# Kernel optimization log

Hardware: AMD Instinct MI355X
Metric: run time of the kernel (lower is better)

Reference implementation:

```python
"""One inference step of a hybrid streaming encoder trunk (DEPTH layers, Hymba-style parallel head groups).

Per layer (sandwich RMSNorm around every sub-layer, post-norm output added to the residual):
  h = RMSNorm_pre(x); z = h @ w_in  (ONE combined projection, columns partitioned:
      [q_A | k_A | v_A | forget_A | q_B | k_B | v_B])
  group A (8 heads x 64): forgetting attention (FoX), per-frame causal, logit += C[t]-C[s],
      C = cumsum log sigmoid(w_f.x + b_f); swept in 128-query blocks; no other positional code.
  group B (8 heads x 64): chunked attention over own chunk + previous 8 chunks (CHUNK=64) with a
      learned per-head relative-position bias indexed by clipped distance t-s.
  per-group RMSNorm on each head-group output, concat, ONE output projection w_out.
  x += RMSNorm_post(mix);  x += RMSNorm_post(SwiGLU(RMSNorm_pre(x))).

Inputs:
  x_prompt (BATCH, SEQ, D_MODEL)         first chunks of new streams, positions 0..SEQ-1
  x_sample (DEC_BATCH, DEC_SEQ, D_MODEL) next frames of running streams, positions PAST_LEN..
  cache_a_k, cache_a_v (DEPTH, DEC_BATCH, PAST_LEN, N_HEADS_A, HEAD_DIM)   FoX K/V rows
  cache_a_logf        (DEPTH, DEC_BATCH, PAST_LEN, N_HEADS_A)              FoX log-forget per row/head
  cache_b_k, cache_b_v (DEPTH, DEC_BATCH, min(8*CHUNK, PAST_LEN), N_HEADS_B, HEAD_DIM)  chunk-band K/V
  weights with a leading DEPTH axis.
Output tuple:
  y_prompt (BATCH, SEQ, D_MODEL), y_sample (DEC_BATCH, DEC_SEQ, D_MODEL),
  new_a_k_prompt, new_a_v_prompt (DEPTH, BATCH, SEQ, N_HEADS_A, HEAD_DIM), new_a_logf_prompt (DEPTH, BATCH, SEQ, N_HEADS_A),
  new_b_k_prompt, new_b_v_prompt (DEPTH, BATCH, min(8*CHUNK, SEQ), N_HEADS_B, HEAD_DIM),
  new_a_k_sample, new_a_v_sample (DEPTH, DEC_BATCH, DEC_SEQ, N_HEADS_A, HEAD_DIM), new_a_logf_sample (DEPTH, DEC_BATCH, DEC_SEQ, N_HEADS_A),
  new_b_k_sample, new_b_v_sample (DEPTH, DEC_BATCH, DEC_SEQ, N_HEADS_B, HEAD_DIM)
"""
import functools
import jax, jax.numpy as jnp
from jax import lax

D_MODEL = 1024
BATCH = 16
SEQ = 2048
DEPTH = 1
DEC_BATCH = 8
DEC_SEQ = 16
PAST_LEN = 1024

CHUNK = 64
HEAD_DIM = 64
N_HEADS_A = 8
N_HEADS_B = 8
WIDTH_A = N_HEADS_A * HEAD_DIM
WIDTH_B = N_HEADS_B * HEAD_DIM
MIX_WIDTH = WIDTH_A + WIDTH_B
Q_BLOCK = 128
LEFT_CHUNKS = 8
LEFT_REACH = LEFT_CHUNKS * CHUNK
BAND = LEFT_REACH + CHUNK
REL_CLIP = 128
D_FF = -(-(8 * D_MODEL) // (3 * 256)) * 256
D_IN = 3 * WIDTH_A + N_HEADS_A + 3 * WIDTH_B
EPS = 1e-6
SCALE = HEAD_DIM ** -0.5


def rmsnorm(x, g):
    xf = x.astype(jnp.float32)
    y = xf * lax.rsqrt(jnp.mean(xf * xf, axis=-1, keepdims=True) + EPS)
    return (y * g.astype(jnp.float32)).astype(x.dtype)


def project_in(h, w_in, b_forget):
    z = h @ w_in
    splits = [WIDTH_A, 2 * WIDTH_A, 3 * WIDTH_A, 3 * WIDTH_A + N_HEADS_A,
              3 * WIDTH_A + N_HEADS_A + WIDTH_B, 3 * WIDTH_A + N_HEADS_A + 2 * WIDTH_B]
    qa, ka, va, fa, qb, kb, vb = jnp.split(z, splits, axis=-1)
    heads = lambda t, n: t.reshape(t.shape[:-1] + (n, HEAD_DIM))
    logf = jax.nn.log_sigmoid((fa + b_forget).astype(jnp.float32))
    return (heads(qa, N_HEADS_A), heads(ka, N_HEADS_A), heads(va, N_HEADS_A), logf,
            heads(qb, N_HEADS_B), heads(kb, N_HEADS_B), heads(vb, N_HEADS_B))


def attend(q, k, v, bias, valid):
    s = jnp.einsum('bqhd,bkhd->bhqk', q, k).astype(jnp.float32) * SCALE + bias
    s = jnp.where(valid, s, -jnp.inf)
    p = jax.nn.softmax(s, axis=-1)
    return jnp.einsum('bhqk,bkhd->bqhd', p.astype(v.dtype), v)


def rel_bias_matrix(rel_bias, dist):
    idx = jnp.clip(dist, -REL_CLIP, REL_CLIP) + REL_CLIP
    return rel_bias[:, idx].astype(jnp.float32)


def fox_prompt(q, k, v, logf):
    b, s = q.shape[0], q.shape[1]
    nb = s // Q_BLOCK
    c = jnp.cumsum(logf, axis=1).transpose(0, 2, 1)
    q_blocks = q.reshape(b, nb, Q_BLOCK, N_HEADS_A, HEAD_DIM).transpose(1, 0, 2, 3, 4)
    c_blocks = c.reshape(b, N_HEADS_A, nb, Q_BLOCK).transpose(2, 0, 1, 3)
    spos = jnp.arange(s)

    def one_block(args):
        qb_, cq, blk = args
        tpos = blk * Q_BLOCK + jnp.arange(Q_BLOCK)
        bias = cq[..., :, None] - c[..., None, :]
        valid = spos[None, :] <= tpos[:, None]
        return attend(qb_, k, v, bias, valid)

    out = lax.map(one_block, (q_blocks, c_blocks, jnp.arange(nb)))
    return out.transpose(1, 0, 2, 3, 4).reshape(b, s, N_HEADS_A, HEAD_DIM)


def fox_sample(q, k, v, logf, cache_k, cache_v, cache_logf):
    p_len, t_len = cache_k.shape[1], q.shape[1]
    k_all = jnp.concatenate([cache_k, k], axis=1)
    v_all = jnp.concatenate([cache_v, v], axis=1)
    c = jnp.cumsum(jnp.concatenate([cache_logf.astype(jnp.float32), logf], axis=1), axis=1)
    c = c.transpose(0, 2, 1)
    bias = c[..., p_len:, None] - c[..., None, :]
    valid = jnp.arange(p_len + t_len)[None, :] <= (p_len + jnp.arange(t_len))[:, None]
    return attend(q, k_all, v_all, bias, valid)


def band_prompt(q, k, v, rel_bias):
    b, s = q.shape[0], q.shape[1]
    nc = s // CHUNK
    pad = ((0, 0), (LEFT_REACH, 0), (0, 0), (0, 0))
    kp, vp = jnp.pad(k, pad), jnp.pad(v, pad)
    i = jnp.arange(CHUNK)
    j = jnp.arange(BAND)
    bias = rel_bias_matrix(rel_bias, i[:, None] + LEFT_REACH - j[None, :])

    def one_chunk(ci):
        start = ci * CHUNK
        qc = lax.dynamic_slice_in_dim(q, start, CHUNK, axis=1)
        kband = lax.dynamic_slice_in_dim(kp, start, BAND, axis=1)
        vband = lax.dynamic_slice_in_dim(vp, start, BAND, axis=1)
        valid = (start + j - LEFT_REACH) >= 0
        return attend(qc, kband, vband, bias, valid[None, :])

    out = lax.map(one_chunk, jnp.arange(nc))
    return out.transpose(1, 0, 2, 3, 4).reshape(b, s, N_HEADS_B, HEAD_DIM)


def band_sample(q, k, v, rel_bias, cache_k, cache_v):
    l_len, t_len = cache_k.shape[1], q.shape[1]
    k_all = jnp.concatenate([cache_k, k], axis=1)
    v_all = jnp.concatenate([cache_v, v], axis=1)
    dist = jnp.arange(t_len)[:, None] + l_len - jnp.arange(l_len + t_len)[None, :]
    bias = rel_bias_matrix(rel_bias, dist)
    return attend(q, k_all, v_all, bias, True)


def trunk_layer(x, fox_fn, band_fn, norm_mix_pre, w_in, b_forget, gain_out_a, gain_out_b,
                w_out, norm_mix_post, norm_ffn_pre, w_gate, w_up, w_down, norm_ffn_post):
    h = rmsnorm(x, norm_mix_pre)
    qa, ka, va, logf, qb, kb, vb = project_in(h, w_in, b_forget)
    oa = fox_fn(qa, ka, va, logf)
    ob = band_fn(qb, kb, vb)
    oa = rmsnorm(oa.reshape(oa.shape[:-2] + (WIDTH_A,)), gain_out_a)
    ob = rmsnorm(ob.reshape(ob.shape[:-2] + (WIDTH_B,)), gain_out_b)
    mix = jnp.concatenate([oa, ob], axis=-1) @ w_out
    x = x + rmsnorm(mix, norm_mix_post)
    hf = rmsnorm(x, norm_ffn_pre)
    ff = (jax.nn.silu(hf @ w_gate) * (hf @ w_up)) @ w_down
    x = x + rmsnorm(ff, norm_ffn_post)
    return x, (ka, va, logf, kb, vb)


def setup_inputs(seed: int = 0) -> dict:
    key = jax.random.key(seed)
    ks = jax.random.split(key, 20)
    nrm = jax.random.normal
    f32 = jnp.float32
    b_len = min(LEFT_REACH, PAST_LEN)
    gain = lambda k, n: 1.0 + 0.05 * nrm(k, (DEPTH, n), f32)
    return {
        "x_prompt": nrm(ks[0], (BATCH, SEQ, D_MODEL), f32),
        "x_sample": nrm(ks[1], (DEC_BATCH, DEC_SEQ, D_MODEL), f32),
        "cache_a_k": nrm(ks[2], (DEPTH, DEC_BATCH, PAST_LEN, N_HEADS_A, HEAD_DIM), f32),
        "cache_a_v": nrm(ks[3], (DEPTH, DEC_BATCH, PAST_LEN, N_HEADS_A, HEAD_DIM), f32),
        "cache_a_logf": jax.nn.log_sigmoid(4.0 + nrm(ks[4], (DEPTH, DEC_BATCH, PAST_LEN, N_HEADS_A), f32)),
        "cache_b_k": nrm(ks[5], (DEPTH, DEC_BATCH, b_len, N_HEADS_B, HEAD_DIM), f32),
        "cache_b_v": nrm(ks[6], (DEPTH, DEC_BATCH, b_len, N_HEADS_B, HEAD_DIM), f32),
        "norm_mix_pre": gain(ks[7], D_MODEL),
        "w_in": nrm(ks[8], (DEPTH, D_MODEL, D_IN), f32) * D_MODEL ** -0.5,
        "b_forget": 4.0 + 0.5 * nrm(ks[9], (DEPTH, N_HEADS_A), f32),
        "rel_bias": 0.1 * nrm(ks[10], (DEPTH, N_HEADS_B, 2 * REL_CLIP + 1), f32),
        "gain_out_a": gain(ks[11], WIDTH_A),
        "gain_out_b": gain(ks[12], WIDTH_B),
        "w_out": nrm(ks[13], (DEPTH, MIX_WIDTH, D_MODEL), f32) * MIX_WIDTH ** -0.5,
        "norm_mix_post": gain(ks[14], D_MODEL),
        "norm_ffn_pre": gain(ks[15], D_MODEL),
        "w_gate": nrm(ks[16], (DEPTH, D_MODEL, D_FF), f32) * D_MODEL ** -0.5,
        "w_up": nrm(ks[17], (DEPTH, D_MODEL, D_FF), f32) * D_MODEL ** -0.5,
        "w_down": nrm(ks[18], (DEPTH, D_FF, D_MODEL), f32) * D_FF ** -0.5,
        "norm_ffn_post": gain(ks[19], D_MODEL),
    }


def reference(x_prompt, x_sample, cache_a_k, cache_a_v, cache_a_logf, cache_b_k, cache_b_v,
              norm_mix_pre, w_in, b_forget, rel_bias, gain_out_a, gain_out_b, w_out,
              norm_mix_post, norm_ffn_pre, w_gate, w_up, w_down, norm_ffn_post):
    xp, xs = x_prompt, x_sample
    keep = min(LEFT_REACH, x_prompt.shape[1])
    pa_k, pa_v, pa_f, pb_k, pb_v = [], [], [], [], []
    sa_k, sa_v, sa_f, sb_k, sb_v = [], [], [], [], []
    for l in range(DEPTH):
        weights = (norm_mix_pre[l], w_in[l], b_forget[l], gain_out_a[l], gain_out_b[l], w_out[l],
                   norm_mix_post[l], norm_ffn_pre[l], w_gate[l], w_up[l], w_down[l], norm_ffn_post[l])
        xp, (ka, va, lf, kb, vb) = trunk_layer(
            xp, fox_prompt, functools.partial(band_prompt, rel_bias=rel_bias[l]), *weights)
        pa_k.append(ka); pa_v.append(va); pa_f.append(lf)
        pb_k.append(kb[:, kb.shape[1] - keep:]); pb_v.append(vb[:, vb.shape[1] - keep:])
        xs, (ka, va, lf, kb, vb) = trunk_layer(
            xs,
            functools.partial(fox_sample, cache_k=cache_a_k[l], cache_v=cache_a_v[l], cache_logf=cache_a_logf[l]),
            functools.partial(band_sample, rel_bias=rel_bias[l], cache_k=cache_b_k[l], cache_v=cache_b_v[l]),
            *weights)
        sa_k.append(ka); sa_v.append(va); sa_f.append(lf); sb_k.append(kb); sb_v.append(vb)
    st = jnp.stack
    return (xp, xs, st(pa_k), st(pa_v), st(pa_f), st(pb_k), st(pb_v),
            st(sa_k), st(sa_v), st(sa_f), st(sb_k), st(sb_v))
```

## Files before the change

### kernel.hip

```cpp
#include <hip/hip_runtime.h>
#include <hip/hip_cooperative_groups.h>
#include <hip/hip_bf16.h>
#include <cstdio>
#include <cstdint>
#include <cmath>
namespace cg = cooperative_groups;

constexpr int DMODEL = 1024, NB = 16, SEQ = 2048, MP = NB * SEQ  , SBATCH = 8, STOK = 16, MS = SBATCH * STOK  ;
constexpr int MTOT = MP + MS  , MPAD = 33024  , PAST = 1024, BLEN = 512;
constexpr int DFF = 2816, DIN = 3080, NQKV = 3072, NGU = 2 * DFF;
constexpr float EPS = 1e-6f, LOG2E = 1.4426950408889634f;
constexpr float C2 = 0.125f * 1.4426950408889634f;
constexpr size_t O_Y = 0, O_AKP = 33685504, O_AVP = 50462720, O_LFP = 67239936, O_BKP = 67502080, O_BVP = 71696384,
                 O_AKS = 75890688, O_AVS = 75956224, O_LFS = 76021760, O_BKS = 76022784, O_BVS = 76088320, O_END = 76153856;
namespace pg8 {
#define PG8_LAS __attribute__((address_space(3)))
typedef unsigned short bf16_t;
typedef short bf16x8 __attribute__((ext_vector_type(8)));
typedef float f32x4 __attribute__((ext_vector_type(4)));
typedef unsigned u32x4 __attribute__((ext_vector_type(4)));
constexpr int BM = 256, BK = 64, HALF = 128, HTB = HALF * BK * 2  , STAGE_BYTES = 8 * HTB, NXCD = 8, WGM = 8;

__host__ __device__ __forceinline__ int lds_byte(int r, int c) { const int st = (r >> 4) * 2 + (c >> 5), rr = r & 15, cc = c & 31, ob = rr * 64 + cc * 2; return st * 1024 + (ob ^ (((ob >> 9) & 1) << 5)); }
__host__ __device__ __forceinline__ void stage_rc(int b, int& R, int& C) { const int st = b / 1024, sb = b % 1024, swz = sb ^ (((sb >> 9) & 1) << 5); R = (st >> 1) * 16 + swz / 64; C = (st & 1) * 32 + (swz % 64) / 2; }
// ... 435 lines not shown
  #undef VRD
  #undef KRD
  #undef STEP
  #undef ENDW
  {auto rr=__builtin_amdgcn_permlane32_swap(__float_as_uint(l_reg),__float_as_uint(l_reg),false,false);l_reg=__uint_as_float(rr[0])+__uint_as_float(rr[1]);}
  if(hi==0)wsf[32+r32]=l_reg;asm volatile("s_waitcnt lgkmcnt(0)":::"memory");
  float rli[16];
  #pragma unroll
  for(int r=0;r<16;++r)rli[r]=__builtin_amdgcn_rcpf(wsf[32+crow(r,hi)]);
  bf16*Ow=O+(rowbase+q0+wid*QBLK)*DMO+h*D;
  { bf16*stg=(bf16*)(shm+LDS_OST)+wid*2048;
    #pragma unroll
    for(int r=0;r<16;++r){const int orow=crow(r,hi);
      #pragma unroll
      for(int d0=0;d0<2;++d0)stg[orow*64+d0*32+r32]=__float2bfloat16(o[d0][r]*rli[r]);}
    asm volatile("s_waitcnt lgkmcnt(0)":::"memory");
    #pragma unroll
    for(int i=0;i<4;++i){const int row=i*8+(lane>>3),ch=lane&7; const u32x4 v=*(const u32x4*)(stg+row*64+ch*8); ATTN_STORE16(Ow+(long)row*DMO+ch*8,v);
      if(!NOSSQ){float sq=0.f;
      #pragma unroll
      for(int e=0;e<4;++e){const float lo_=__uint_as_float(v[e]<<16),hi_=__uint_as_float(v[e]&0xffff0000u);sq+=lo_*lo_+hi_*hi_;}
      sq+=__shfl_xor(sq,1);sq+=__shfl_xor(sq,2);sq+=__shfl_xor(sq,4);
      if(ch==0)SSQ[(rowbase+q0+wid*QBLK+row)*16+hidx]=sq;}} }
  asm volatile("s_waitcnt lgkmcnt(0)\n\ts_barrier":::"memory");
  #undef DMA_K
  #undef DMA_V
  #undef POST
  #undef CMASK
  #undef START
  #undef RESC
  #undef ROT
}
constexpr int ATTN_LDS_BYTES=LDS_TOTAL;
#undef SBAR
#undef WAIT_BAR
}
constexpr int NWAVES = 8;
constexpr size_t MiB = 1u << 20;
constexpr size_t WS_WIN = 2 * MiB, WS_WOUT = 8 * MiB, WS_WGU = 10 * MiB, WS_WDN = 21 * MiB;
constexpr size_t WS_CBP = 28 * MiB, WS_CBS = 29 * MiB, WS_TAB = 29 * MiB + 512 * 1024, WS_SSQ = 30 * MiB;
constexpr size_t WS_CTL = 0, WS_MIXS = 32 * MiB + 256 * 1024;
constexpr size_t WS_XN = 33 * MiB;
constexpr size_t WS_XN2 = 98 * MiB;
constexpr size_t WS_QKV = 163 * MiB;
constexpr size_t WS_FF = 357 * MiB;
constexpr size_t WS_END = 487 * MiB;
static_assert(WS_XN + (size_t)MPAD * 1024 * 2 <= WS_XN2 && WS_XN2 + (size_t)MPAD * 1024 * 2 <= WS_QKV && WS_QKV + (size_t)MPAD * 3072 * 2 <= WS_FF && WS_FF + (size_t)MPAD * 1024 * 4 <= WS_END, "ws map");
static_assert(WS_SSQ + (size_t)MPAD * 16 * 4 <= WS_XN && WS_WDN + (size_t)1024 * DFF * 2 <= WS_CBP && WS_WGU + (size_t)NGU * 1024 * 2 <= WS_WDN, "ws map 2");
constexpr int RING_BYTES = 131072, TAB_OFF = RING_BYTES  , LDS_BYTES = 147456;

#define LAS __attribute__((address_space(3)))
typedef unsigned short bf16;
typedef unsigned v4u __attribute__((ext_vector_type(4)));
typedef float f32x4 __attribute__((ext_vector_type(4)));
__device__ __forceinline__ unsigned f2bf(float f) { unsigned u = __builtin_bit_cast(unsigned, f); return (u + 0x7fffu + ((u >> 16) & 1u)) >> 16; }
__device__ __forceinline__ unsigned pk2(float lo, float hi) { return f2bf(lo) | (f2bf(hi) << 16); }
__device__ __forceinline__ float bf2f(bf16 b) { return __uint_as_float((unsigned)b << 16); }
__device__ __forceinline__ float wave_sum(float v) {
#pragma unroll
    for (int o = 1; o < 64; o <<= 1) v += __shfl_xor(v, o);
    return v;
}
__device__ __forceinline__ float wave_max(float v) {
#pragma unroll
    for (int o = 1; o < 64; o <<= 1) v = fmaxf(v, __shfl_xor(v, o));
    return v;
}

#ifndef PH
#define PH 255
#endif
#ifndef DUP
#define DUP 0
#endif
#ifndef AM
#define AM 7
#endif
#define XB_TMO      128
#define XB_XCNT(j)  (256  + 64 * (j))
#define XB_XSUB(j)  (1280 + 64 * (j))
#define XB_XGEN(j)  (2304 + 64 * (j))
#define XB_TOP      3328
#define XB_TOPGEN   3392
#define XCD_BAR_WORDS 3456
#define XB_SPIN_CAP (1u << 18)

__device__ __forceinline__ unsigned xb_ld(unsigned* p)              { return __hip_atomic_load(p, __ATOMIC_RELAXED, __HIP_MEMORY_SCOPE_AGENT); }
__device__ __forceinline__ unsigned xb_add(unsigned* p, unsigned v) { return __hip_atomic_fetch_add(p, v, __ATOMIC_RELAXED, __HIP_MEMORY_SCOPE_AGENT); }
__device__ __forceinline__ unsigned xb_xcc_id() { return (unsigned)__builtin_amdgcn_s_getreg((3 << 11) | 20) & 0xFu; }
#define XB_SPIN(cond, bar) do { unsigned _sp = 0; while (cond) { __builtin_amdgcn_s_sleep(1); \
    if ((++_sp & 255u) == 0u) { if (xb_ld(&(bar)[XB_TMO])) break; if (_sp > XB_SPIN_CAP) { atomicAdd(&(bar)[XB_TMO], 1u); break; } } } } while (0)

struct XcdBarrier {
    unsigned* bar; unsigned x;
    volatile LAS unsigned* st;
};

__device__ __forceinline__ XcdBarrier xcd_barrier_post(unsigned* bar, volatile LAS unsigned* st) {
    XcdBarrier b; b.bar = bar; b.x = xb_xcc_id(); b.st = st;
    if (threadIdx.x == 0) (void)xb_add(&bar[XB_XCNT(b.x)], 1u);
    return b;
}
__device__ __forceinline__ void xcd_barrier_complete(unsigned* bar, unsigned x, unsigned& nloc, unsigned& nx) {
    const unsigned G = gridDim.x * gridDim.y * gridDim.z;
    unsigned sum, cnt, mine, sp = 0u;
    for (;;) {
        sum = 0u; cnt = 0u; mine = 0u;
#pragma unroll
        for (unsigned j = 0; j < 16; ++j) { const unsigned c = xb_ld(&bar[XB_XCNT(j)]); sum += c; cnt += (c > 0u) ? 1u : 0u; mine = (j == x) ? c : mine; }
        if (sum == G) break;
        __builtin_amdgcn_s_sleep(1);
        if ((++sp & 255u) == 0u) { if (xb_ld(&bar[XB_TMO])) break; if (sp > XB_SPIN_CAP) { atomicAdd(&bar[XB_TMO], 1u); break; } }
    }
    nloc = mine > 0u ? mine : 1u; nx = cnt > 0u ? cnt : 1u;
}

__device__ __forceinline__ void xcd_barrier(const XcdBarrier& b) {
    asm volatile("s_waitcnt vmcnt(0)" ::: "memory");
    __syncthreads();
    if (threadIdx.x == 0) {
        unsigned* bar = b.bar;
        __builtin_amdgcn_s_waitcnt(0);
        unsigned nloc = b.st[0], nx = b.st[1];
        if (nloc == 0u) { xcd_barrier_complete(bar, b.x, nloc, nx); b.st[0] = nloc; b.st[1] = nx; }
        const unsigned old = xb_add(&bar[XB_XSUB(b.x)], 1u);
        const unsigned gen = old / nloc;
        if (old + 1u == (gen + 1u) * nloc) {
            __builtin_amdgcn_fence(__ATOMIC_RELEASE, "agent");
            asm volatile("s_waitcnt vmcnt(0)" ::: "memory");
            const unsigned og = xb_add(&bar[XB_TOP], 1u);
            const unsigned tg = og / nx;
            if (og + 1u == (tg + 1u) * nx) xb_add(&bar[XB_TOPGEN], 1u);
            else XB_SPIN(xb_ld(&bar[XB_TOPGEN]) == tg, bar);
            __builtin_amdgcn_fence(__ATOMIC_ACQUIRE, "agent");
            xb_add(&bar[XB_XGEN(b.x)], 1u);
            asm volatile("s_waitcnt vmcnt(0)" ::: "memory");
        } else {
            XB_SPIN(xb_ld(&bar[XB_XGEN(b.x)]) == gen, bar);
            __builtin_amdgcn_fence(__ATOMIC_ACQUIRE, "agent");
            asm volatile("s_waitcnt vmcnt(0)" ::: "memory");
        }
    }
    __syncthreads();
}

struct Args { const float* in[20]; float* out; unsigned char* ws; };

__device__ __forceinline__ void p0_transpose_item(const float* src, int ldw, bf16* dst, int Kd, const float* kscale, LAS float* scr, int lane) {
#pragma unroll 8
    for (int i = 0; i < 32; ++i) { const int kk = 2 * i + (lane >> 5); float v = src[(size_t)kk * ldw + (lane & 31)]; if (kscale) v *= kscale[kk]; scr[kk * 33 + (lane & 31)] = v; }
    asm volatile("s_waitcnt lgkmcnt(0)" ::: "memory");
    const int c = lane & 7;
#pragma unroll
    for (int j = 0; j < 4; ++j) { const int n = (lane >> 3) + 8 * j; const LAS float* s = scr + (8 * c) * 33 + n;
        v4u o; o.x = pk2(s[0 * 33], s[1 * 33]); o.y = pk2(s[2 * 33], s[3 * 33]); o.z = pk2(s[4 * 33], s[5 * 33]); o.w = pk2(s[6 * 33], s[7 * 33]);
        *(v4u*)(dst + (size_t)n * Kd + 8 * c) = o; }
    asm volatile("s_waitcnt lgkmcnt(0)" ::: "memory");
}

typedef short bf16x8q __attribute__((ext_vector_type(8)));
__device__ __forceinline__ bf16x8q cvt8(const f32x4 x, const f32x4 y) { v4u r; r.x = pk2(x[0], x[1]); r.y = pk2(x[2], x[3]); r.z = pk2(y[0], y[1]); r.w = pk2(y[2], y[3]); return __builtin_bit_cast(bf16x8q, r); }
__device__ __forceinline__ void sample_attn_item(const Args& a, unsigned char* ws, LAS unsigned char* lds, int item) {
    int tid_ = threadIdx.x; asm volatile("" : "+v"(tid_)); const int tid = tid_, lane = tid & 63, wave = __builtin_amdgcn_readfirstlane(tid >> 6), fr = lane & 15, fq = lane >> 4;
    const int type = item >> 6, s = (item >> 3) & 7, h = item & 7;
    const int ncache = type ? BLEN : PAST, nk = ncache + STOK, ntiles = nk >> 4;
    const float* Kc = (type ? a.in[5] : a.in[2]) + (size_t)s * ncache * 512 + h * 64;
    const float* Vc = (type ? a.in[6] : a.in[3]) + (size_t)s * ncache * 512 + h * 64;
    const float* Kn = a.out + (type ? O_BKS : O_AKS) + (size_t)s * STOK * 512 + h * 64;
    const float* Vn = a.out + (type ? O_BVS : O_AVS) + (size_t)s * STOK * 512 + h * 64;
    const bf16* QKV = (const bf16*)(ws + WS_QKV);
    bf16* O = (bf16*)(ws + WS_XN);
    float* SSQ = (float*)(ws + WS_SSQ);
    const float* cbg = type ? (const float*)(ws + WS_TAB) + h * 2048 : (const float*)(ws + WS_CBS) + (size_t)(s * 8 + h) * 1040;
    constexpr int SCP = 1060;
    LAS float* SC = (LAS float*)lds;
    LAS float* LL = (LAS float*)(lds + 16 * SCP * 4);
    LAS float* OP = (LAS float*)(lds + 16 * SCP * 4 + 256);
    const bf16* qrow = QKV + (size_t)(MP + s * STOK + fr) * NQKV + (type ? 1536 : 0) + h * 64 + 8 * fq;
    const bf16x8q qf0 = *(const bf16x8q*)qrow, qf1 = *(const bf16x8q*)(qrow + 32);
    for (int t0 = wave; t0 < ntiles; t0 += 24) {
        f32x4 kk[3][4];
#pragma unroll
        for (int u = 0; u < 3; ++u) { const int t = t0 + 8 * u, tt = t < ntiles ? t : ntiles - 1, key = 16 * tt + fr;
            const float* kr = (key < ncache ? Kc + (size_t)key * 512 : Kn + (size_t)(key - ncache) * 512) + 8 * fq;
            kk[u][0] = *(const f32x4*)kr; kk[u][1] = *(const f32x4*)(kr + 4); kk[u][2] = *(const f32x4*)(kr + 32); kk[u][3] = *(const f32x4*)(kr + 36); }
        __builtin_amdgcn_sched_barrier(0);
#pragma unroll
        for (int u = 0; u < 3; ++u) { const int t = t0 + 8 * u;
            if (t < ntiles) {
                f32x4 acc = __builtin_amdgcn_mfma_f32_16x16x32_bf16(cvt8(kk[u][0], kk[u][1]), qf0, (f32x4){0.f, 0.f, 0.f, 0.f}, 0, 0, 0);
                acc = __builtin_amdgcn_mfma_f32_16x16x32_bf16(cvt8(kk[u][2], kk[u][3]), qf1, acc, 0, 0, 0);
                const int k0 = 16 * t + 4 * fq;
                if (type == 0) { const f32x4 bb = *(const f32x4*)(cbg + k0); acc = acc + bb;
#pragma unroll
                    for (int e = 0; e < 4; ++e) if (k0 + e > ncache + fr) acc[e] = -INFINITY; }
                else {
#pragma unroll
                    for (int e = 0; e < 4; ++e) { int d = fr + BLEN - (k0 + e); d = d < -128 ? -128 : (d > 128 ? 128 : d); acc[e] += cbg[d + 128]; } }
                *(LAS f32x4*)(SC + fr * SCP + k0) = acc;
            } }
    }
    __syncthreads();
    {
        const int i0 = 2 * wave, i1 = i0 + 1;
        float m0 = -INFINITY, m1 = -INFINITY;
        for (int j = lane; j < nk; j += 64) { m0 = fmaxf(m0, SC[i0 * SCP + j]); m1 = fmaxf(m1, SC[i1 * SCP + j]); }
        m0 = wave_max(m0); m1 = wave_max(m1);
        float l0 = 0.f, l1 = 0.f;
        for (int j = lane; j < nk; j += 64) { const float p0 = __builtin_amdgcn_exp2f(SC[i0 * SCP + j] - m0), p1 = __builtin_amdgcn_exp2f(SC[i1 * SCP + j] - m1); SC[i0 * SCP + j] = p0; SC[i1 * SCP + j] = p1; l0 += p0; l1 += p1; }
        l0 = wave_sum(l0); l1 = wave_sum(l1);
        if (lane == 0) { LL[i0] = l0; LL[i1] = l1; }
    }
    __syncthreads();
    {
        float o[16];
#pragma unroll
        for (int q = 0; q < 16; ++q) o[q] = 0.f;
        for (int t0 = wave; t0 < ntiles; t0 += 16) {
            float vv[2][16];
#pragma unroll
            for (int u = 0; u < 2; ++u) { const int t = t0 + 8 * u, tt = t < ntiles ? t : ntiles - 1;
#pragma unroll
                for (int k = 0; k < 16; ++k) { const int key = 16 * tt + k; vv[u][k] = (key < ncache ? Vc + (size_t)key * 512 : Vn + (size_t)(key - ncache) * 512)[lane]; } }
            __builtin_amdgcn_sched_barrier(0);
#pragma unroll
            for (int u = 0; u < 2; ++u) { const int t = t0 + 8 * u;
                if (t < ntiles) {
#pragma unroll
                    for (int q = 0; q < 16; ++q) {
#pragma unroll
                        for (int g = 0; g < 4; ++g) { const f32x4 p = *(const LAS f32x4*)(SC + q * SCP + 16 * t + 4 * g);
                            o[q] += p[0] * vv[u][4 * g] + p[1] * vv[u][4 * g + 1] + p[2] * vv[u][4 * g + 2] + p[3] * vv[u][4 * g + 3]; } }
                } }
        }
#pragma unroll
        for (int q = 0; q < 16; ++q) OP[(wave * 16 + q) * 64 + lane] = o[q];
    }
    __syncthreads();
#pragma unroll
    for (int r = 0; r < 2; ++r) { const int q = wave + 8 * r; float sum = 0.f;
#pragma unroll
        for (int w = 0; w < 8; ++w) sum += OP[(w * 16 + q) * 64 + lane];
        const float ov = sum / LL[q]; const unsigned b = f2bf(ov); const size_t row = (size_t)(MP + s * STOK + q);
        O[row * 1024 + type * 512 + h * 64 + lane] = (bf16)b;
        const float f = __uint_as_float(b << 16); const float qs = wave_sum(f * f);
        if (lane == 0) SSQ[row * 16 + type * 8 + h] = qs; }
    __syncthreads();
}

__device__ __forceinline__ void rowpass_mix(const float* mixrow, const float* xrow, float* yrow, bf16* xn2row, const f32x4 (&g1)[4], const f32x4 (&g2)[4], int lane) {
    const f32x4* mr = (const f32x4*)mixrow + lane; const f32x4* xr = (const f32x4*)xrow + lane;
    f32x4 v[4], x[4]; float ss = 0.f;
#pragma unroll
    for (int j = 0; j < 4; ++j) { v[j] = mr[64 * j]; x[j] = xr[64 * j]; ss += (v[j][0] * v[j][0] + v[j][1] * v[j][1]) + (v[j][2] * v[j][2] + v[j][3] * v[j][3]); }
    const float rstd = 1.0f / sqrtf(wave_sum(ss) * (1.f / 1024.f) + EPS);
    float s2 = 0.f; f32x4* yr = (f32x4*)yrow + lane;
#pragma unroll
    for (int j = 0; j < 4; ++j) { x[j] = x[j] + v[j] * rstd * g1[j]; yr[64 * j] = x[j]; s2 += (x[j][0] * x[j][0] + x[j][1] * x[j][1]) + (x[j][2] * x[j][2] + x[j][3] * x[j][3]); }
    const float r2 = 1.0f / sqrtf(wave_sum(s2) * (1.f / 1024.f) + EPS);
    unsigned long long* o8 = (unsigned long long*)xn2row + lane;
#pragma unroll
    for (int j = 0; j < 4; ++j) { const f32x4 t = x[j] * r2 * g2[j]; o8[64 * j] = (unsigned long long)pk2(t[0], t[1]) | ((unsigned long long)pk2(t[2], t[3]) << 32); }
}
__device__ __forceinline__ void rowpass_ff(const float* ffrow, float* yrow, const f32x4 (&g3)[4], int lane) {
    const f32x4* fr = (const f32x4*)ffrow + lane; f32x4* yr = (f32x4*)yrow + lane;
    f32x4 v[4], x[4]; float ss = 0.f;
#pragma unroll
    for (int j = 0; j < 4; ++j) { v[j] = fr[64 * j]; x[j] = yr[64 * j]; ss += (v[j][0] * v[j][0] + v[j][1] * v[j][1]) + (v[j][2] * v[j][2] + v[j][3] * v[j][3]); }
    const float rstd = 1.0f / sqrtf(wave_sum(ss) * (1.f / 1024.f) + EPS);
#pragma unroll
    for (int j = 0; j < 4; ++j) yr[64 * j] = x[j] + v[j] * rstd * g3[j];
}

typedef short bf16x8v __attribute__((ext_vector_type(8)));
template <int U> __device__ __forceinline__ void skinny_k(const bf16* Arow, const bf16* B0row, const bf16* B1row, int ksteps, f32x4& acc0, f32x4& acc1) {
    const bf16x8v* ap = (const bf16x8v*)Arow; const bf16x8v* b0p = (const bf16x8v*)B0row; const bf16x8v* b1p = (const bf16x8v*)B1row;
    for (int k0 = 0; k0 < ksteps; k0 += U) {
        bf16x8v av[U], b0[U], b1[U];
#pragma unroll
        for (int u = 0; u < U; ++u) { av[u] = ap[4 * (k0 + u)]; b0[u] = b0p[4 * (k0 + u)]; b1[u] = b1p[4 * (k0 + u)]; }
        __builtin_amdgcn_sched_barrier(0);
#pragma unroll
        for (int u = 0; u < U; ++u) { acc0 = __builtin_amdgcn_mfma_f32_16x16x32_bf16(b0[u], av[u], acc0, 0, 0, 0); acc1 = __builtin_amdgcn_mfma_f32_16x16x32_bf16(b1[u], av[u], acc1, 0, 0, 0); }
    }
}
__device__ __forceinline__ void slab_rendezvous(unsigned* cnt, unsigned total, int tid) {
    __threadfence(); __syncthreads();
    if (tid == 0) { __hip_atomic_fetch_add(cnt, 1u, __ATOMIC_RELAXED, __HIP_MEMORY_SCOPE_AGENT);
        unsigned spins = 0; while (__hip_atomic_load(cnt, __ATOMIC_RELAXED, __HIP_MEMORY_SCOPE_AGENT) < total && ++spins < (1u << 22)) __builtin_amdgcn_s_sleep(2); }
    __syncthreads(); __threadfence();
}
#define SK_TID() int tid_ = threadIdx.x; asm volatile("" : "+v"(tid_)); const int tid = tid_, lane = tid & 63, wave = __builtin_amdgcn_readfirstlane(tid >> 6), fr = lane & 15, fq = lane >> 4, row = 16 * wave + fr; (void)tid
__device__ __forceinline__ void s1_slab(int j, const bf16* XN, const bf16* Win_t, bf16* QKV, float* out) {
    SK_TID();
    f32x4 acc[2] = {(f32x4){0.f, 0.f, 0.f, 0.f}, (f32x4){0.f, 0.f, 0.f, 0.f}};
    skinny_k<16>(XN + (size_t)(MP + row) * 1024 + 8 * fq, Win_t + (size_t)(32 * j + fr) * 1024 + 8 * fq, Win_t + (size_t)(32 * j + 16 + fr) * 1024 + 8 * fq, 32, acc[0], acc[1]);
    const int type = (32 * j) >> 9; const float sc = (type == 0 || type == 3) ? C2 : 1.f;
    float* fb = (type == 1) ? out + O_AKS : (type == 2) ? out + O_AVS : (type == 4) ? out + O_BKS : (type == 5) ? out + O_BVS : nullptr;
#pragma unroll
    for (int f = 0; f < 2; ++f) { const int col = 32 * j + 16 * f + 4 * fq; const f32x4 v = acc[f];
        if (fb) *(f32x4*)(fb + (size_t)row * 512 + (col & 511)) = v;
        *(unsigned long long*)(QKV + (size_t)(MP + row) * NQKV + col) = (unsigned long long)pk2(v[0] * sc, v[1] * sc) | ((unsigned long long)pk2(v[2] * sc, v[3] * sc) << 32); }
}
__device__ __forceinline__ void s3_slab(int j, const bf16* O, const bf16* Wout_t, const float* SSQ, float* MIXS) {
    SK_TID();
    const f32x4* sp = (const f32x4*)(SSQ + (size_t)(MP + row) * 16); const f32x4 s0 = sp[0], s1 = sp[1], s2 = sp[2], s3 = sp[3];
    const float qa = ((s0[0] + s0[1]) + (s0[2] + s0[3])) + ((s1[0] + s1[1]) + (s1[2] + s1[3])), qb = ((s2[0] + s2[1]) + (s2[2] + s2[3])) + ((s3[0] + s3[1]) + (s3[2] + s3[3]));
    const float ra = 1.0f / sqrtf(qa * (1.f / 512.f) + EPS), rb = 1.0f / sqrtf(qb * (1.f / 512.f) + EPS);
    f32x4 acc[2] = {(f32x4){0.f, 0.f, 0.f, 0.f}, (f32x4){0.f, 0.f, 0.f, 0.f}};
    const bf16* ar = O + (size_t)(MP + row) * 1024 + 8 * fq; const bf16* b0 = Wout_t + (size_t)(32 * j + fr) * 1024 + 8 * fq; const bf16* b1 = b0 + 16 * 1024;
    skinny_k<16>(ar, b0, b1, 16, acc[0], acc[1]);
    const float rr = ra / rb; acc[0] = acc[0] * rr; acc[1] = acc[1] * rr;
    skinny_k<16>(ar + 512, b0 + 512, b1 + 512, 16, acc[0], acc[1]);
#pragma unroll
    for (int f = 0; f < 2; ++f) *(f32x4*)(MIXS + (size_t)row * 1024 + 32 * j + 16 * f + 4 * fq) = acc[f] * rb;
}
__device__ __forceinline__ void s4_slab(int j, const bf16* XN2, const bf16* Wgu_t, bf16* H) {
    SK_TID();
    const int g0 = 256 * ((16 * j) >> 7) + ((16 * j) & 127);
    f32x4 acc[2] = {(f32x4){0.f, 0.f, 0.f, 0.f}, (f32x4){0.f, 0.f, 0.f, 0.f}};
    skinny_k<16>(XN2 + (size_t)(MP + row) * 1024 + 8 * fq, Wgu_t + (size_t)(g0 + fr) * 1024 + 8 * fq, Wgu_t + (size_t)(g0 + 128 + fr) * 1024 + 8 * fq, 32, acc[0], acc[1]);
    float hv[4];
#pragma unroll
    for (int e = 0; e < 4; ++e) { const float g = acc[0][e], up = acc[1][e]; hv[e] = g * up * __builtin_amdgcn_rcpf(1.0f + __builtin_amdgcn_exp2f(-g * LOG2E)); }
    *(unsigned long long*)(H + (size_t)(MP + row) * DFF + 16 * j + 4 * fq) = (unsigned long long)pk2(hv[0], hv[1]) | ((unsigned long long)pk2(hv[2], hv[3]) << 32);
}
__device__ __forceinline__ void s5_slab(int j, const bf16* H, const bf16* Wdn_t, float* FFS) {
    SK_TID();
    f32x4 acc[2] = {(f32x4){0.f, 0.f, 0.f, 0.f}, (f32x4){0.f, 0.f, 0.f, 0.f}};
    skinny_k<11>(H + (size_t)(MP + row) * DFF + 8 * fq, Wdn_t + (size_t)(32 * j + fr) * DFF + 8 * fq, Wdn_t + (size_t)(32 * j + 16 + fr) * DFF + 8 * fq, DFF / 32, acc[0], acc[1]);
#pragma unroll
    for (int f = 0; f < 2; ++f) *(f32x4*)(FFS + (size_t)row * 1024 + 32 * j + 16 * f + 4 * fq) = acc[f];
}

__global__ void __launch_bounds__(NWAVES * 64, 2) fwd_megakernel(Args a) {
    extern __shared__ __attribute__((aligned(16))) unsigned char lds_raw[];
    cg::grid_group grid = cg::this_grid();
    LAS unsigned char* lds = (LAS unsigned char*)lds_raw;
#define FRESH_TID() int tid_ = threadIdx.x; asm volatile("" : "+v"(tid_)); const int tid = tid_, lane = tid & 63, wave = __builtin_amdgcn_readfirstlane(tid >> 6); const int gw = vcu * NWAVES + wave; (void)lane; (void)gw
    const int G = gridDim.x, bx = blockIdx.x;
    const int vcu = (G % 8 == 0) ? (bx % 8) * (G / 8) + bx / 8 : bx;
    unsigned char* ws = a.ws;
    const float* xp = a.in[0]; const float* xs = a.in[1];
    bf16* Win_t = (bf16*)(ws + WS_WIN); bf16* Wout_t = (bf16*)(ws + WS_WOUT); bf16* Wgu_t = (bf16*)(ws + WS_WGU); bf16* Wdn_t = (bf16*)(ws + WS_WDN);
    bf16* XN = (bf16*)(ws + WS_XN); bf16* XN2 = (bf16*)(ws + WS_XN2); bf16* QKV = (bf16*)(ws + WS_QKV); bf16* HB = (bf16*)(ws + WS_QKV);
    float* MIX = (float*)(ws + WS_QKV); float* FF = (float*)(ws + WS_FF); float* SSQ = (float*)(ws + WS_SSQ);
    float* CBP = (float*)(ws + WS_CBP); float* CBS = (float*)(ws + WS_CBS); float* TAB = (float*)(ws + WS_TAB);
    float* Y = a.out + O_Y; float* MIXS = (float*)(ws + WS_MIXS); unsigned* ctl = (unsigned*)(ws + WS_CTL); LAS unsigned* lflag = (LAS unsigned*)(lds + TAB_OFF + 2048);
    const int NGW = G * NWAVES;
    volatile LAS unsigned* bst = (volatile LAS unsigned*)(lds + TAB_OFF + 4096);
    if (threadIdx.x < 2) bst[threadIdx.x] = 0u;
    __syncthreads();
    const XcdBarrier bar = xcd_barrier_post(ctl + 4096, bst);
    if (gridDim.y == 12345u) grid.sync();

#if PH & 1
    for (int rep_ = 0; rep_ < ((DUP & 1) ? 2 : 1); ++rep_) {
        FRESH_TID();
        LAS float* scr = (LAS float*)(lds + wave * 16384);
        constexpr int I_IN = 16 * 96, I_OUT = 16 * 32, I_G = 16 * 88, I_D = 44 * 32, NITEMS = I_IN + I_OUT + 2 * I_G + I_D;
        for (int it = gw; it < NITEMS; it += NGW) {
            int r = it;
            if (r < I_IN) { const int kb = r / 96, nb = r % 96, n0 = nb * 32, sc0 = n0 < 1536 ? n0 : n0 + 8;
                p0_transpose_item(a.in[8] + (size_t)(kb * 64) * DIN + sc0, DIN, Win_t + (size_t)n0 * 1024 + kb * 64, 1024, nullptr, scr, lane); continue; } r -= I_IN;
            if (r < I_OUT) { const int kb = r / 32, nb = r % 32, k0 = kb * 64; const float* ks = (k0 < 512 ? a.in[11] + k0 : a.in[12] + (k0 - 512));
                p0_transpose_item(a.in[13] + (size_t)k0 * 1024 + nb * 32, 1024, Wout_t + (size_t)(nb * 32) * 1024 + k0, 1024, ks, scr, lane); continue; } r -= I_OUT;
            if (r < 2 * I_G) { const int up = r >= I_G; if (up) r -= I_G; const int kb = r / 88, nb = r % 88, n0 = nb * 32, drow = 256 * (n0 / 128) + (up ? 128 : 0) + (n0 % 128);
                p0_transpose_item((up ? a.in[17] : a.in[16]) + (size_t)(kb * 64) * DFF + n0, DFF, Wgu_t + (size_t)drow * 1024 + kb * 64, 1024, nullptr, scr, lane); continue; } r -= 2 * I_G;
            { const int kb = r / 32, nb = r % 32;
                p0_transpose_item(a.in[18] + (size_t)(kb * 64) * 1024 + nb * 32, 1024, Wdn_t + (size_t)(nb * 32) * DFF + kb * 64, DFF, nullptr, scr, lane); }
        }
        {
            float wf[16][8];
#pragma unroll
            for (int j = 0; j < 4; ++j)
#pragma unroll
                for (int e = 0; e < 4; ++e) { const int k = 256 * j + 4 * lane + e; const f32x4* p = (const f32x4*)(a.in[8] + (size_t)k * DIN + 1536); const f32x4 u0 = p[0], u1 = p[1];
                    wf[4 * j + e][0] = u0[0]; wf[4 * j + e][1] = u0[1]; wf[4 * j + e][2] = u0[2]; wf[4 * j + e][3] = u0[3]; wf[4 * j + e][4] = u1[0]; wf[4 * j + e][5] = u1[1]; wf[4 * j + e][6] = u1[2]; wf[4 * j + e][7] = u1[3]; }
            f32x4 gv[4];
#pragma unroll
            for (int j = 0; j < 4; ++j) gv[j] = ((const f32x4*)a.in[7])[64 * j + lane];
            const float bfv = a.in[9][lane & 7];
            for (int m = gw; m < MTOT; m += NGW) {
                const f32x4* xr = (const f32x4*)(m < MP ? xp + (size_t)m * 1024 : xs + (size_t)(m - MP) * 1024) + lane;
                f32x4 v[4]; float ss = 0.f;
#pragma unroll
                for (int j = 0; j < 4; ++j) { v[j] = xr[64 * j]; ss += (v[j][0] * v[j][0] + v[j][1] * v[j][1]) + (v[j][2] * v[j][2] + v[j][3] * v[j][3]); }
                const float rstd = 1.0f / sqrtf(wave_sum(ss) * (1.f / 1024.f) + EPS);
                float z[8];
#pragma unroll
                for (int c = 0; c < 8; ++c) z[c] = 0.f;
                unsigned long long* o8 = (unsigned long long*)(XN + (size_t)m * 1024) + lane;
#pragma unroll
                for (int j = 0; j < 4; ++j) { v[j] = v[j] * rstd * gv[j];
                    o8[64 * j] = (unsigned long long)pk2(v[j][0], v[j][1]) | ((unsigned long long)pk2(v[j][2], v[j][3]) << 32);
#pragma unroll
                    for (int e = 0; e < 4; ++e)
#pragma unroll
                        for (int c = 0; c < 8; ++c) z[c] += v[j][e] * wf[4 * j + e][c]; }
#pragma unroll
                for (int c = 0; c < 8; ++c) z[c] = wave_sum(z[c]);
                float zz = z[0];
#pragma unroll
                for (int c = 1; c < 8; ++c) zz = (lane == c) ? z[c] : zz;
                if (lane < 8) { const float t = zz + bfv; const float lf = fminf(t, 0.f) - log1pf(expf(-fabsf(t)));
                    if (m < MP) a.out[O_LFP + (size_t)m * 8 + lane] = lf; else a.out[O_LFS + (size_t)(m - MP) * 8 + lane] = lf; }
            }
        }
        for (int i = bx * 512 + tid; i < (MPAD - MTOT) * 1024 * 2 / 16; i += G * 512) ((v4u*)(XN + (size_t)MTOT * 1024))[i] = (v4u){0u, 0u, 0u, 0u};
    }
#endif
    xcd_barrier(bar);

#if PH & 2
    for (int rep_ = 0; rep_ < ((DUP & 2) ? 2 : 1); ++rep_) {
        FRESH_TID();
        if (bx < 192) {
            const bool smp = bx >= 128; const int bb = smp ? (bx - 128) >> 3 : bx >> 3, h = bx & 7; const int n = smp ? PAST + STOK : SEQ;
            float v[4];
#pragma unroll
            for (int e = 0; e < 4; ++e) { const int i = 4 * tid + e; float x = 0.f;
                if (i < n) { if (!smp) x = a.out[O_LFP + ((size_t)bb * SEQ + i) * 8 + h]; else x = i < PAST ? a.in[4][((size_t)bb * PAST + i) * 8 + h] : a.out[O_LFS + ((size_t)bb * STOK + (i - PAST)) * 8 + h]; }
                v[e] = x; }
            v[1] += v[0]; v[2] += v[1]; v[3] += v[2];
            const float tot = v[3]; float sc = tot;
#pragma unroll
            for (int o = 1; o < 64; o <<= 1) { const float t = __shfl_up(sc, o); if (lane >= o) sc += t; }
            LAS float* wt = (LAS float*)lds;
            if (lane == 63) wt[wave] = sc;
            __syncthreads();
            float base = sc - tot;
            for (int w = 0; w < wave; ++w) base += wt[w];
            float* dst = smp ? CBS + (size_t)(bb * 8 + h) * 1040 : CBP + (size_t)(bb * 8 + h) * SEQ;
#pragma unroll
            for (int e = 0; e < 4; ++e) { const int i = 4 * tid + e; if (i < n) dst[i] = -(base + v[e]) * LOG2E; }
        } else if (bx < 224) {
            const int idx = (bx - 192) * 512 + tid, h = idx >> 11, i = idx & 2047; TAB[idx] = i < 256 ? (a.in[10][h * 257 + i] - a.in[10][h * 257 + 256]) * LOG2E : 0.f;
        }
        __syncthreads();
        pg8::Gemm g{XN, Win_t, MP, NQKV, 1024}; pg8::StaticOrder S; S.init(MP, NQKV, G, bx);
        pg8::EpiQKV E{QKV, a.out};
        pg8::gemm_phase<pg8::EpiQKV, pg8::StaticOrder, true, true>(lds, g, S, E);
        for (int j = G - 1 - bx; j < NQKV / 32; j += G) s1_slab(j, XN, Win_t, QKV, a.out);
    }
#endif
    xcd_barrier(bar);

#if PH & 4
    for (int rep_ = 0; rep_ < ((DUP & 4) ? 2 : 1); ++rep_) {
        FRESH_TID();
        using abf = attn_body::bf16;
        const abf* Qb = (const abf*)QKV; abf* Ob = (abf*)XN;
        for (int v = vcu; v < 256; v += G) {
            const int pr = v >> 1, half = v & 1, b = pr >> 3, h = pr & 7;
            const float* cbg = CBP + (size_t)(b * 8 + h) * SEQ; const float* tbg = TAB + h * 2048;
            const unsigned long long sched = half ? 0x89FE12345ull : 0xDCBA067ull;
            const int nun = half ? 9 : 7;
            for (int i = 0; i < nun; ++i) { const int e = (int)((sched >> (4 * i)) & 15ull), qb = e & 7;
                if (e < 8) {
#if AM & 1
                    attn_body::attn_unit<0, 8>(b, h, qb, Qb, Qb + 512, Qb + 1024, Ob, SSQ, h, cbg, (char*)lds_raw);
#endif
                } else {
#if AM & 2
                    attn_body::attn_unit<1, 8>(b, h, qb, Qb + 1536, Qb + 2048, Qb + 2560, Ob + 512, SSQ, 8 + h, tbg, (char*)lds_raw);
#endif
                }
            }
#if AM & 4
            if (half == 0 && pr < 128) sample_attn_item(a, ws, lds, pr);
#endif
        }
    }
#endif
    xcd_barrier(bar);

#if PH & 8
    for (int rep_ = 0; rep_ < ((DUP & 8) ? 2 : 1); ++rep_) {
        FRESH_TID();
        pg8::Gemm g{XN, Wout_t, MP, 1024, 1024}; pg8::StaticOrder S; S.init(MP, 1024, G, bx);
        LAS float* tab = (LAS float*)(lds + TAB_OFF);
        pg8::Unit u;
        for (int i = 0; S.next(i, u); ++i) {
            if (tid < 256) { const f32x4* sp = (const f32x4*)(SSQ + (size_t)(u.pm * 256 + tid) * 16); const f32x4 s0 = sp[0], s1 = sp[1], s2 = sp[2], s3 = sp[3];
                const float qa = ((s0[0] + s0[1]) + (s0[2] + s0[3])) + ((s1[0] + s1[1]) + (s1[2] + s1[3])), qb = ((s2[0] + s2[1]) + (s2[2] + s2[3])) + ((s3[0] + s3[1]) + (s3[2] + s3[3]));
                const float ra = 1.0f / sqrtf(fabsf(qa) * (1.f / 512.f) + EPS), rb = 1.0f / sqrtf(fabsf(qb) * (1.f / 512.f) + EPS);
                tab[2 * tid] = ra / rb; tab[2 * tid + 1] = rb; }
            __syncthreads();
            pg8::EpiF32<true> E{MIX, 1024, tab};
            pg8::gemm_phase<pg8::EpiF32<true>, pg8::OneUnit, false, true>(lds, g, pg8::OneUnit{u}, E);
            __syncthreads();
        }
        if (rep_ == 0) for (int j = G - 1 - bx; j < 32; j += G) {
            s3_slab(j, XN, Wout_t, SSQ, MIXS);
            slab_rendezvous(ctl, 32u, tid);
            if (wave < 4) { const int r = 4 * j + wave;
                f32x4 g1[4], g2[4];
#pragma unroll
                for (int q = 0; q < 4; ++q) { g1[q] = ((const f32x4*)a.in[14])[64 * q + lane]; g2[q] = ((const f32x4*)a.in[15])[64 * q + lane]; }
                rowpass_mix(MIXS + (size_t)r * 1024, xs + (size_t)r * 1024, Y + (size_t)(MP + r) * 1024, XN2 + (size_t)(MP + r) * 1024, g1, g2, lane); }
        }
    }
#endif
    xcd_barrier(bar);

#if PH & 16
    for (int rep_ = 0; rep_ < ((DUP & 16) ? 2 : 1); ++rep_) {
        FRESH_TID();
        f32x4 g1[4], g2[4];
#pragma unroll
        for (int j = 0; j < 4; ++j) { g1[j] = ((const f32x4*)a.in[14])[64 * j + lane]; g2[j] = ((const f32x4*)a.in[15])[64 * j + lane]; }
        for (int m = gw; m < MP; m += NGW) rowpass_mix(MIX + (size_t)m * 1024, xp + (size_t)m * 1024, Y + (size_t)m * 1024, XN2 + (size_t)m * 1024, g1, g2, lane);
    }
#endif
    xcd_barrier(bar);

#if PH & 32
    for (int rep_ = 0; rep_ < ((DUP & 32) ? 2 : 1); ++rep_) {
        FRESH_TID();
        pg8::Gemm g{XN2, Wgu_t, MP, NGU, 1024}; pg8::StaticOrder S; S.init(MP, NGU, G, bx);
        pg8::EpiSwiGLU E{HB};
        pg8::gemm_phase<pg8::EpiSwiGLU, pg8::StaticOrder, true, true>(lds, g, S, E);
        for (int j = G - 1 - bx; j < DFF / 16; j += G) s4_slab(j, XN2, Wgu_t, HB);
    }
#endif
    xcd_barrier(bar);

#if PH & 64
    for (int rep_ = 0; rep_ < ((DUP & 64) ? 2 : 1); ++rep_) {
        FRESH_TID();
        pg8::Gemm g{HB, Wdn_t, MP, 1024, DFF}; pg8::StaticOrder S; S.init(MP, 1024, G, bx);
        pg8::EpiF32<false> E{FF, 1024, nullptr};
        pg8::gemm_phase<pg8::EpiF32<false>, pg8::StaticOrder, true, true>(lds, g, S, E);
        if (rep_ == 0) for (int j = G - 1 - bx; j < 32; j += G) {
            s5_slab(j, HB, Wdn_t, MIXS);
            slab_rendezvous(ctl + 64, 32u, tid);
            if (wave < 4) { const int r = 4 * j + wave;
                f32x4 g3[4];
#pragma unroll
                for (int q = 0; q < 4; ++q) g3[q] = ((const f32x4*)a.in[19])[64 * q + lane];
                rowpass_ff(MIXS + (size_t)r * 1024, Y + (size_t)(MP + r) * 1024, g3, lane); }
        }
    }
#endif
    xcd_barrier(bar);

#if PH & 128
    for (int rep_ = 0; rep_ < ((DUP & 128) ? 2 : 1); ++rep_) {
        FRESH_TID();
        f32x4 g3[4];
#pragma unroll
        for (int j = 0; j < 4; ++j) g3[j] = ((const f32x4*)a.in[19])[64 * j + lane];
        for (int m = gw; m < MP; m += NGW) rowpass_ff(FF + (size_t)m * 1024, Y + (size_t)m * 1024, g3, lane);
    }
#endif
}

extern "C" void kernel_launch(void* const* d_in, const int* in_sizes, int n_in, void* d_out, int out_size, void* d_ws, size_t ws_size, hipStream_t stream) {
    static int grid = 0;
    if (grid == 0) {
        if (n_in != 20 || out_size != (int)O_END || ws_size < WS_END) { fprintf(stderr, "kernel_launch: unexpected shapes (n_in %d, out %d, ws %zu)\n", n_in, out_size, ws_size); grid = -1; return; }
        int dev = 0, cus = 0, per_cu = 0;
        hipGetDevice(&dev); hipDeviceGetAttribute(&cus, hipDeviceAttributeMultiprocessorCount, dev);
        hipFuncSetAttribute((const void*)fwd_megakernel, hipFuncAttributeMaxDynamicSharedMemorySize, LDS_BYTES);
        hipOccupancyMaxActiveBlocksPerMultiprocessor(&per_cu, (const void*)fwd_megakernel, NWAVES * 64, LDS_BYTES);
        (void)hipGetLastError();
        if (per_cu < 1) { fprintf(stderr, "kernel_launch: occupancy query says %d blocks/CU\n", per_cu); per_cu = 1; }
        grid = cus;
    }
    if (grid < 0) return;
    if (hipMemsetAsync((char*)d_ws + WS_CTL, 0, 65536, stream) != hipSuccess) { fprintf(stderr, "kernel_launch: memset of the control words failed\n"); return; }
    Args a{};
    for (int i = 0; i < 20; ++i) a.in[i] = (const float*)d_in[i];
    a.out = (float*)d_out; a.ws = (unsigned char*)d_ws;
    void* args[] = {&a};
    hipError_t e = hipLaunchCooperativeKernel((const void*)fwd_megakernel, dim3(grid), dim3(NWAVES * 64), args, LDS_BYTES, stream);
    if (e != hipSuccess) fprintf(stderr, "cooperative launch failed: %s (grid %d)\n", hipGetErrorString(e), grid);
}
```

Measured before the change: 1.377 ms.

## Split-K the sample-path out and down projections with atomics, drop slab rendezvous

The skinny sample-row projections (output projection and FFN down projection) are split along K into 8 items per column slab, which gives 256 work items spread over all blocks instead of 32 slabs. Partial sums are combined with float atomics into a MIXS buffer that is zeroed beforehand. The spin-wait rendezvous that gated the per-row norm pass is removed, and that pass moves into the following row-pass phase after the grid barrier. This trades extra atomic traffic and zeroing for more parallelism and no spinning, and the per-group RMS scale is now applied per K split.

```diff
diff --git a/kernel.hip b/kernel.hip
--- a/kernel.hip
+++ b/kernel.hip
@@ -761,18 +761,18 @@
         if (fb) *(f32x4*)(fb + (size_t)row * 512 + (col & 511)) = v;
         *(unsigned long long*)(QKV + (size_t)(MP + row) * NQKV + col) = (unsigned long long)pk2(v[0] * sc, v[1] * sc) | ((unsigned long long)pk2(v[2] * sc, v[3] * sc) << 32); }
 }
-__device__ __forceinline__ void s3_slab(int j, const bf16* O, const bf16* Wout_t, const float* SSQ, float* MIXS) {
+__device__ __forceinline__ void s3_item(int j, int ks, const bf16* O, const bf16* Wout_t, const float* SSQ, float* MIXS) {
     SK_TID();
-    const f32x4* sp = (const f32x4*)(SSQ + (size_t)(MP + row) * 16); const f32x4 s0 = sp[0], s1 = sp[1], s2 = sp[2], s3 = sp[3];
-    const float qa = ((s0[0] + s0[1]) + (s0[2] + s0[3])) + ((s1[0] + s1[1]) + (s1[2] + s1[3])), qb = ((s2[0] + s2[1]) + (s2[2] + s2[3])) + ((s3[0] + s3[1]) + (s3[2] + s3[3]));
-    const float ra = 1.0f / sqrtf(qa * (1.f / 512.f) + EPS), rb = 1.0f / sqrtf(qb * (1.f / 512.f) + EPS);
+    const f32x4* sp = (const f32x4*)(SSQ + (size_t)(MP + row) * 16 + (ks >= 4 ? 8 : 0)); const f32x4 s0 = sp[0], s1 = sp[1];
+    const float qq = ((s0[0] + s0[1]) + (s0[2] + s0[3])) + ((s1[0] + s1[1]) + (s1[2] + s1[3]));
+    const float rr = 1.0f / sqrtf(qq * (1.f / 512.f) + EPS);
     f32x4 acc[2] = {(f32x4){0.f, 0.f, 0.f, 0.f}, (f32x4){0.f, 0.f, 0.f, 0.f}};
-    const bf16* ar = O + (size_t)(MP + row) * 1024 + 8 * fq; const bf16* b0 = Wout_t + (size_t)(32 * j + fr) * 1024 + 8 * fq; const bf16* b1 = b0 + 16 * 1024;
-    skinny_k<16>(ar, b0, b1, 16, acc[0], acc[1]);
-    const float rr = ra / rb; acc[0] = acc[0] * rr; acc[1] = acc[1] * rr;
-    skinny_k<16>(ar + 512, b0 + 512, b1 + 512, 16, acc[0], acc[1]);
-#pragma unroll
-    for (int f = 0; f < 2; ++f) *(f32x4*)(MIXS + (size_t)row * 1024 + 32 * j + 16 * f + 4 * fq) = acc[f] * rb;
+    const bf16* ar = O + (size_t)(MP + row) * 1024 + 128 * ks + 8 * fq; const bf16* b0 = Wout_t + (size_t)(32 * j + fr) * 1024 + 128 * ks + 8 * fq;
+    skinny_k<4>(ar, b0, b0 + 16 * 1024, 4, acc[0], acc[1]);
+#pragma unroll
+    for (int f = 0; f < 2; ++f)
+#pragma unroll
+        for (int e = 0; e < 4; ++e) __hip_atomic_fetch_add(MIXS + (size_t)row * 1024 + 32 * j + 16 * f + 4 * fq + e, acc[f][e] * rr, __ATOMIC_RELAXED, __HIP_MEMORY_SCOPE_AGENT);
 }
 __device__ __forceinline__ void s4_slab(int j, const bf16* XN2, const bf16* Wgu_t, bf16* H) {
     SK_TID();
@@ -784,12 +784,15 @@
     for (int e = 0; e < 4; ++e) { const float g = acc[0][e], up = acc[1][e]; hv[e] = g * up * __builtin_amdgcn_rcpf(1.0f + __builtin_amdgcn_exp2f(-g * LOG2E)); }
     *(unsigned long long*)(H + (size_t)(MP + row) * DFF + 16 * j + 4 * fq) = (unsigned long long)pk2(hv[0], hv[1]) | ((unsigned long long)pk2(hv[2], hv[3]) << 32);
 }
-__device__ __forceinline__ void s5_slab(int j, const bf16* H, const bf16* Wdn_t, float* FFS) {
+__device__ __forceinline__ void s5_item(int j, int ks, const bf16* H, const bf16* Wdn_t, float* FFS) {
     SK_TID();
     f32x4 acc[2] = {(f32x4){0.f, 0.f, 0.f, 0.f}, (f32x4){0.f, 0.f, 0.f, 0.f}};
-    skinny_k<11>(H + (size_t)(MP + row) * DFF + 8 * fq, Wdn_t + (size_t)(32 * j + fr) * DFF + 8 * fq, Wdn_t + (size_t)(32 * j + 16 + fr) * DFF + 8 * fq, DFF / 32, acc[0], acc[1]);
-#pragma unroll
-    for (int f = 0; f < 2; ++f) *(f32x4*)(FFS + (size_t)row * 1024 + 32 * j + 16 * f + 4 * fq) = acc[f];
+    const bf16* b0 = Wdn_t + (size_t)(32 * j + fr) * DFF + 352 * ks + 8 * fq;
+    skinny_k<11>(H + (size_t)(MP + row) * DFF + 352 * ks + 8 * fq, b0, b0 + 16 * DFF, 11, acc[0], acc[1]);
+#pragma unroll
+    for (int f = 0; f < 2; ++f)
+#pragma unroll
+        for (int e = 0; e < 4; ++e) __hip_atomic_fetch_add(FFS + (size_t)row * 1024 + 32 * j + 16 * f + 4 * fq + e, acc[f][e], __ATOMIC_RELAXED, __HIP_MEMORY_SCOPE_AGENT);
 }
 
 __global__ void __launch_bounds__(NWAVES * 64, 2) fwd_megakernel(Args a) {
@@ -896,6 +899,7 @@
         } else if (bx < 224) {
             const int idx = (bx - 192) * 512 + tid, h = idx >> 11, i = idx & 2047; TAB[idx] = i < 256 ? (a.in[10][h * 257 + i] - a.in[10][h * 257 + 256]) * LOG2E : 0.f;
         }
+        for (int i = bx * 512 + tid; i < MS * 1024 / 4; i += G * 512) ((f32x4*)MIXS)[i] = (f32x4){0.f, 0.f, 0.f, 0.f};
         __syncthreads();
         pg8::Gemm g{XN, Win_t, MP, NQKV, 1024}; pg8::StaticOrder S; S.init(MP, NQKV, G, bx);
         pg8::EpiQKV E{QKV, a.out};
@@ -950,14 +954,8 @@
             pg8::gemm_phase<pg8::EpiF32<true>, pg8::OneUnit, false, true>(lds, g, pg8::OneUnit{u}, E);
             __syncthreads();
         }
-        if (rep_ == 0) for (int j = G - 1 - bx; j < 32; j += G) {
-            s3_slab(j, XN, Wout_t, SSQ, MIXS);
-            slab_rendezvous(ctl, 32u, tid);
-            if (wave < 4) { const int r = 4 * j + wave;
-                f32x4 g1[4], g2[4];
-#pragma unroll
-                for (int q = 0; q < 4; ++q) { g1[q] = ((const f32x4*)a.in[14])[64 * q + lane]; g2[q] = ((const f32x4*)a.in[15])[64 * q + lane]; }
-                rowpass_mix(MIXS + (size_t)r * 1024, xs + (size_t)r * 1024, Y + (size_t)(MP + r) * 1024, XN2 + (size_t)(MP + r) * 1024, g1, g2, lane); }
+        if (rep_ == 0) {
+            for (int it = bx; it < 256; it += G) s3_item(it & 31, it >> 5, XN, Wout_t, SSQ, MIXS);
         }
     }
 #endif
@@ -969,6 +967,7 @@
         f32x4 g1[4], g2[4];
 #pragma unroll
         for (int j = 0; j < 4; ++j) { g1[j] = ((const f32x4*)a.in[14])[64 * j + lane]; g2[j] = ((const f32x4*)a.in[15])[64 * j + lane]; }
+        if (bx < 16) { const int r = 8 * bx + wave; rowpass_mix(MIXS + (size_t)r * 1024, xs + (size_t)r * 1024, Y + (size_t)(MP + r) * 1024, XN2 + (size_t)(MP + r) * 1024, g1, g2, lane); }
         for (int m = gw; m < MP; m += NGW) rowpass_mix(MIX + (size_t)m * 1024, xp + (size_t)m * 1024, Y + (size_t)m * 1024, XN2 + (size_t)m * 1024, g1, g2, lane);
     }
 #endif
@@ -977,6 +976,7 @@
 #if PH & 32
     for (int rep_ = 0; rep_ < ((DUP & 32) ? 2 : 1); ++rep_) {
         FRESH_TID();
+        for (int i = bx * 512 + tid; i < MS * 1024 / 4; i += G * 512) ((f32x4*)MIXS)[i] = (f32x4){0.f, 0.f, 0.f, 0.f};
         pg8::Gemm g{XN2, Wgu_t, MP, NGU, 1024}; pg8::StaticOrder S; S.init(MP, NGU, G, bx);
         pg8::EpiSwiGLU E{HB};
         pg8::gemm_phase<pg8::EpiSwiGLU, pg8::StaticOrder, true, true>(lds, g, S, E);
@@ -991,14 +991,8 @@
         pg8::Gemm g{HB, Wdn_t, MP, 1024, DFF}; pg8::StaticOrder S; S.init(MP, 1024, G, bx);
         pg8::EpiF32<false> E{FF, 1024, nullptr};
         pg8::gemm_phase<pg8::EpiF32<false>, pg8::StaticOrder, true, true>(lds, g, S, E);
-        if (rep_ == 0) for (int j = G - 1 - bx; j < 32; j += G) {
-            s5_slab(j, HB, Wdn_t, MIXS);
-            slab_rendezvous(ctl + 64, 32u, tid);
-            if (wave < 4) { const int r = 4 * j + wave;
-                f32x4 g3[4];
-#pragma unroll
-                for (int q = 0; q < 4; ++q) g3[q] = ((const f32x4*)a.in[19])[64 * q + lane];
-                rowpass_ff(MIXS + (size_t)r * 1024, Y + (size_t)(MP + r) * 1024, g3, lane); }
+        if (rep_ == 0) {
+            for (int it = bx; it < 256; it += G) s5_item(it & 31, it >> 5, HB, Wdn_t, MIXS);
         }
     }
 #endif
@@ -1010,6 +1004,7 @@
         f32x4 g3[4];
 #pragma unroll
         for (int j = 0; j < 4; ++j) g3[j] = ((const f32x4*)a.in[19])[64 * j + lane];
+        if (bx < 16) { const int r = 8 * bx + wave; rowpass_ff(MIXS + (size_t)r * 1024, Y + (size_t)(MP + r) * 1024, g3, lane); }
         for (int m = gw; m < MP; m += NGW) rowpass_ff(FF + (size_t)m * 1024, Y + (size_t)m * 1024, g3, lane);
     }
 #endif
```

After: 1.291 ms. 6.3% less time.
